# Kernel tuning notes

Hardware: AMD Instinct MI355X
Metric: run time of the kernel (lower is better)

Reference implementation:

```python
import math
import jax, jax.numpy as jnp
from jax import lax

D_MODEL = 1024
BATCH = 32
SEQ = 256
DEPTH = 4
DEC_BATCH = 8
DEC_SEQ = 2048

GRID_W = 64
N_EVEN = (DEPTH + 1) // 2
N_ODD = DEPTH // 2
N_DIR = 2
N_MOD = 6
D_FF = 4 * D_MODEL
EPS = 1e-6
POS_BASE = 10000.0
D_A = D_MODEL // 2
S5_GROUP = 16
G_A = D_A // S5_GROUP
P_A = 64
D_B = D_MODEL // 2
H_B = 4
DK_B = D_B // H_B
DV_B = D_B // H_B
CHUNK = 64
CONV_K = 4
CONV_LEFT = (CONV_K - 1) // 2
D_RNN = D_MODEL
LRU_BLOCKS = 4
LRU_BS = D_RNN // LRU_BLOCKS
LRU_C = 8.0
IN_EVEN = 2 * D_A + 4 * D_B + 2 * N_DIR * H_B
IN_ODD = 2 * D_RNN


def rms_norm(x, g):
    xf = x.astype(jnp.float32)
    y = xf * lax.rsqrt(jnp.mean(xf * xf, axis=-1, keepdims=True) + EPS)
    return y * g.astype(jnp.float32)


def modulate(h, shift, scale):
    return h * (1.0 + scale) + shift


def split_cols(x, sizes):
    out, start = [], 0
    for s in sizes:
        out.append(x[..., start:start + s])
        start += s
    return out


def l2norm(x):
    return x * lax.rsqrt(jnp.sum(x * x, axis=-1, keepdims=True) + EPS)


def grid_sincos(n_tokens):
    f32 = jnp.float32
    rows = n_tokens // GRID_W
    row = jnp.repeat(jnp.arange(rows, dtype=f32), GRID_W)
    col = jnp.tile(jnp.arange(GRID_W, dtype=f32), rows)
    n_freq = D_MODEL // 4
    omega = POS_BASE ** (-jnp.arange(n_freq, dtype=f32) / n_freq)
    ar = row[:, None] * omega
    ac = col[:, None] * omega
    return jnp.concatenate([jnp.sin(ar), jnp.cos(ar), jnp.sin(ac), jnp.cos(ac)], axis=-1)


def dwconv_centred(x, w, b):
    L = x.shape[1]
    xp = jnp.pad(x, ((0, 0), (CONV_LEFT, CONV_K - 1 - CONV_LEFT), (0, 0)))
    out = b.astype(jnp.float32)
    for j in range(CONV_K):
        out = out + xp[:, j:j + L] * w[j].astype(jnp.float32)
    return out


def _real_combine(l, r):
    a_l, b_l = l
    a_r, b_r = r
    return a_l * a_r, a_r * b_l + b_r


def linear_scan(a, b, h0, reverse):
    a_cum, h = lax.associative_scan(_real_combine, (a, b), axis=1, reverse=reverse)
    h = h + a_cum * h0[:, None]
    final = h[:, 0] if reverse else h[:, -1]
    return h, final


def _complex_combine(l, r):
    ar_l, ai_l, br_l, bi_l = l
    ar_r, ai_r, br_r, bi_r = r
    return (ar_l * ar_r - ai_l * ai_r,
            ar_l * ai_r + ai_l * ar_r,
            ar_r * br_l - ai_r * bi_l + br_r,
            ar_r * bi_l + ai_r * br_l + bi_r)


def complex_scan(a_re, a_im, b_re, b_im, h0_re, h0_im, reverse):
    A_re, A_im, h_re, h_im = lax.associative_scan(
        _complex_combine, (a_re, a_im, b_re, b_im), axis=1, reverse=reverse)
    h0r = h0_re[:, None]
    h0i = h0_im[:, None]
    h_re = h_re + A_re * h0r - A_im * h0i
    h_im = h_im + A_re * h0i + A_im * h0r
    if reverse:
        return h_re, h_im, h_re[:, 0], h_im[:, 0]
    return h_re, h_im, h_re[:, -1], h_im[:, -1]


def s5_mixer(u, z, lam_re, lam_im, log_dt, b_re, b_im, c_re, c_im, d_skip, h0_re, h0_im):
    f32 = jnp.float32
    bsz, L, _ = u.shape
    uf = u.astype(f32)
    ug = uf.reshape(bsz, L, G_A, S5_GROUP)
    bu_re = jnp.einsum('blgc,gpc->blgp', ug, b_re.astype(f32))
    bu_im = jnp.einsum('blgc,gpc->blgp', ug, b_im.astype(f32))
    y = uf * d_skip.astype(f32)
    finals_re, finals_im = [], []
    for d in range(N_DIR):
        lr = lam_re[d].astype(f32)
        li = lam_im[d].astype(f32)
        dt = jnp.exp(log_dt[d].astype(f32))[:, None]
        mag = jnp.exp(lr * dt)
        ar = mag * jnp.cos(li * dt)
        ai = mag * jnp.sin(li * dt)
        den = lr * lr + li * li
        fr = ((ar - 1.0) * lr + ai * li) / den
        fi = (ai * lr - (ar - 1.0) * li) / den
        br = fr * bu_re - fi * bu_im
        bi = fr * bu_im + fi * bu_re
        shape = br.shape
        h_re, h_im, f_re, f_im = complex_scan(
            jnp.broadcast_to(ar, shape), jnp.broadcast_to(ai, shape), br, bi,
            h0_re[:, d].astype(f32), h0_im[:, d].astype(f32), reverse=(d == 1))
        y = y + (jnp.einsum('blgp,gcp->blgc', h_re, c_re.astype(f32))
                 - jnp.einsum('blgp,gcp->blgc', h_im, c_im.astype(f32))).reshape(bsz, L, D_A)
        finals_re.append(f_re)
        finals_im.append(f_im)
    out = jax.nn.gelu(y) * jax.nn.sigmoid(z.astype(f32))
    return out, jnp.stack(finals_re, axis=1), jnp.stack(finals_im, axis=1)


def gated_delta_chunked(q, k, v, beta, g, S0):
    bsz, L, H, _ = q.shape
    dv = v.shape[-1]
    n = L // CHUNK

    def to_chunks(t):
        return t.reshape(bsz, n, CHUNK, H, -1).transpose(1, 0, 3, 2, 4)

    qc, kc, vc = to_chunks(q), to_chunks(k), to_chunks(v)
    bc = beta.reshape(bsz, n, CHUNK, H).transpose(1, 0, 3, 2)
    gc = jnp.cumsum(g.reshape(bsz, n, CHUNK, H).transpose(1, 0, 3, 2), axis=-1)
    idx = jnp.arange(CHUNK)
    incl = idx[:, None] >= idx[None, :]
    strict = idx[:, None] > idx[None, :]
    decay = jnp.exp(jnp.where(incl, gc[..., :, None] - gc[..., None, :], -jnp.inf))
    kb = kc * bc[..., None]
    vb = vc * bc[..., None]
    lmat = jnp.where(strict, jnp.einsum('nbhcd,nbhed->nbhce', kb, kc) * decay, 0.0)
    a_mat = lmat + jnp.eye(CHUNK, dtype=lmat.dtype)
    rhs = jnp.concatenate([vb, kb * jnp.exp(gc)[..., None]], axis=-1)
    sol = lax.linalg.triangular_solve(a_mat, rhs, left_side=True, lower=True, unit_diagonal=True)
    u_c, w_c = sol[..., :dv], sol[..., dv:]
    qk = jnp.where(incl, jnp.einsum('nbhcd,nbhed->nbhce', qc, kc) * decay, 0.0)

    def step(S, xs):
        q_i, k_i, u_i, w_i, g_i, qk_i = xs
        v_new = u_i - jnp.einsum('bhck,bhkv->bhcv', w_i, S)
        o_i = (jnp.einsum('bhck,bhkv->bhcv', q_i * jnp.exp(g_i)[..., None], S)
               + jnp.einsum('bhce,bhev->bhcv', qk_i, v_new))
        g_last = g_i[..., -1:]
        S = (S * jnp.exp(g_last)[..., None]
             + jnp.einsum('bhck,bhcv->bhkv', k_i * jnp.exp(g_last - g_i)[..., None], v_new))
        return S, o_i

    S_fin, o = lax.scan(step, S0, (qc, kc, u_c, w_c, gc, qk))
    o = o.transpose(1, 0, 3, 2, 4).reshape(bsz, L, H, dv)
    return o, S_fin


def gdn_mixer(q, k, v, z, a_raw, b_raw, conv_w, conv_b, a_log, dt_bias, o_norm, S0):
    f32 = jnp.float32
    bsz, L, _ = q.shape
    qkv = jax.nn.silu(dwconv_centred(jnp.concatenate([q, k, v], axis=-1).astype(f32), conv_w, conv_b))
    qh, kh, vh = split_cols(qkv, (D_B, D_B, D_B))
    qh = l2norm(qh.reshape(bsz, L, H_B, DK_B)) * (DK_B ** -0.5)
    kh = l2norm(kh.reshape(bsz, L, H_B, DK_B))
    vh = vh.reshape(bsz, L, H_B, DV_B)
    a_raw = a_raw.astype(f32).reshape(bsz, L, N_DIR, H_B)
    b_raw = b_raw.astype(f32).reshape(bsz, L, N_DIR, H_B)
    o = 0.0
    finals = []
    for d in range(N_DIR):
        beta = jax.nn.sigmoid(b_raw[:, :, d])
        g = -jnp.exp(a_log[d].astype(f32)) * jax.nn.softplus(a_raw[:, :, d] + dt_bias[d].astype(f32))
        s0 = S0[:, d].astype(f32)
        if d == 0:
            o_d, s_d = gated_delta_chunked(qh, kh, vh, beta, g, s0)
        else:
            rev = lambda t: jnp.flip(t, axis=1)
            o_d, s_d = gated_delta_chunked(rev(qh), rev(kh), rev(vh), rev(beta), rev(g), s0)
            o_d = rev(o_d)
        o = o + o_d
        finals.append(s_d)
    o = rms_norm(o, o_norm) * jax.nn.silu(z.astype(f32).reshape(bsz, L, H_B, DV_B))
    return o.reshape(bsz, L, D_B), jnp.stack(finals, axis=1)


def rglru_mixer(xb, yb, conv_w, conv_b, w_r, b_r, w_i, b_i, lam, h0):
    f32 = jnp.float32
    bsz, L, _ = xb.shape
    x = dwconv_centred(xb.astype(f32), conv_w, conv_b)
    xblk = x.reshape(bsz, L, LRU_BLOCKS, LRU_BS)
    h_sum = 0.0
    finals = []
    for d in range(N_DIR):
        r = jax.nn.sigmoid(jnp.einsum('blni,nij->blnj', xblk, w_r[d].astype(f32)).reshape(bsz, L, D_RNN)
                           + b_r[d].astype(f32))
        i = jax.nn.sigmoid(jnp.einsum('blni,nij->blnj', xblk, w_i[d].astype(f32)).reshape(bsz, L, D_RNN)
                           + b_i[d].astype(f32))
        log_a = -LRU_C * r * jax.nn.softplus(-lam[d].astype(f32))
        a = jnp.exp(log_a)
        b = jnp.sqrt(-jnp.expm1(2.0 * log_a)) * (i * x)
        h, h_fin = linear_scan(a, b, h0[:, d].astype(f32), reverse=(d == 1))
        h_sum = h_sum + h
        finals.append(h_fin)
    return h_sum * jax.nn.gelu(yb.astype(f32)), jnp.stack(finals, axis=1)


def trunk(x, mod, s5_re0, s5_im0, delta0, lru0, p):
    dtype = x.dtype
    fin_re, fin_im, fin_delta, fin_lru = [], [], [], []
    for l in range(DEPTH):
        sh_m, sc_m, gt_m, sh_f, sc_f, gt_f = jnp.split(mod[l][:, None, :], N_MOD, axis=-1)
        h = modulate(rms_norm(x, p['norm_mix_pre'][l]), sh_m, sc_m)
        if l % 2 == 0:
            e = l // 2
            u_a, z_a, q, k, v, z_b, a_raw, b_raw = split_cols(
                h @ p['w_in_even'][e], (D_A, D_A, D_B, D_B, D_B, D_B, N_DIR * H_B, N_DIR * H_B))
            y_a, f_re, f_im = s5_mixer(u_a, z_a, p['s5_lam_re'][e], p['s5_lam_im'][e], p['s5_log_dt'][e],
                                       p['s5_b_re'][e], p['s5_b_im'][e], p['s5_c_re'][e], p['s5_c_im'][e],
# ... rest of the reference not shown
```

## Files before the change

### kernel.hip

```cpp
#include <hip/hip_runtime.h>
#include <hip/hip_cooperative_groups.h>
#include <cstdio>
#include <cstdint>
namespace cg = cooperative_groups;
__device__ __forceinline__ int bid_fresh() { int t = blockIdx.x; asm volatile("" : "+s"(t)); return t; }
__device__ __forceinline__ int grid_fresh() { int t = gridDim.x; asm volatile("" : "+s"(t)); return t; }
__device__ __forceinline__ int tid_fresh(int w) { asm volatile("" : "+s"(w)); int l; asm volatile("v_mbcnt_lo_u32_b32 %0, -1, 0\n\tv_mbcnt_hi_u32_b32 %0, -1, %0" : "=v"(l)); return w * 64 + l; }

namespace pg8 {
#define PG8_LAS __attribute__((address_space(3)))
typedef unsigned short bf16_t;
typedef short bf16x8 __attribute__((ext_vector_type(8)));
typedef float f32x4 __attribute__((ext_vector_type(4)));
typedef unsigned u32x4 __attribute__((ext_vector_type(4)));
typedef unsigned u32x2 __attribute__((ext_vector_type(2)));
constexpr int BM = 256, BK = 64, HALF = 128, HTB = HALF * BK * 2, STAGE_BYTES = 8 * HTB, NXCD = 8, WGM = 8;

__host__ __device__ __forceinline__ int lds_byte(int r, int c) { const int st = (r >> 4) * 2 + (c >> 5), rr = r & 15, cc = c & 31, ob = rr * 64 + cc * 2; return st * 1024 + (ob ^ (((ob >> 9) & 1) << 5)); }
__host__ __device__ __forceinline__ void stage_rc(int b, int& R, int& C) { const int st = b / 1024, sb = b % 1024, swz = sb ^ (((sb >> 9) & 1) << 5); R = (st >> 1) * 16 + swz / 64; C = (st & 1) * 32 + (swz % 64) / 2; }
__host__ __device__ __forceinline__ int perm32(int rho) { const int n = rho >> 4, i = rho & 15; return 8 * (i >> 2) + 4 * n + (i & 3); }

struct Unit { int pm, pn; };
struct Gemm { const bf16_t* A; const bf16_t* Bt; int M, N, K, lda, ablk, ashift; };

struct StaticOrder {
    int nM, nN, nwg, G, c;
    __host__ __device__ void init(int M, int N, int G_, int c_) { nM = M / BM; nN = N / BM; nwg = nM * nN; G = G_; c = c_; }
    __host__ __device__ bool next(int i, Unit& u) const {
        const long L = (long)i * G + c; if (L >= nwg) return false;
        int wgid = (int)L; { const int q = nwg / NXCD, r = nwg % NXCD, xcd = wgid % NXCD, off = wgid / NXCD; wgid = (xcd < r ? xcd * (q + 1) : r * (q + 1) + (xcd - r) * q) + off; }
        const int nig = WGM * nN, gid = wgid / nig, fm = gid * WGM, gsz = (nM - fm) < WGM ? (nM - fm) : WGM;
        u.pm = fm + ((wgid % nig) % gsz); u.pn = (wgid % nig) / gsz; return true;
    }
};
__device__ __forceinline__ unsigned cvt_pk_bf16(float lo, float hi) { unsigned r; asm volatile("v_cvt_pk_bf16_f32 %0, %1, %2" : "=v"(r) : "v"(lo), "v"(hi)); return r; }

template <class Epi>
__device__ __forceinline__ void gemm_phase(int wid0, PG8_LAS unsigned char* lds, const Gemm g, const StaticOrder& S, const Epi& E) {
    const int tid = tid_fresh(wid0), wid = __builtin_amdgcn_readfirstlane(tid >> 6), lane = tid & 63, wr = wid >> 2, wc = wid & 3, fr = lane & 15, fq = lane >> 4;
    const int K = g.K, nt = K / BK, lda = g.lda;
    unsigned voffA[2], voffB[2];
#pragma unroll
    for (int i = 0; i < 2; ++i) { int R, C; stage_rc(tid * 16 + i * 8192, R, C); const int Rb = (R & ~31) + perm32(R & 31);
        voffA[i] = (unsigned)(R * lda + C) * 2u; voffB[i] = (unsigned)(Rb * K + C) * 2u; }
    const size_t kstep = (size_t)(BK * 2);
    const size_t hstepA = (size_t)HALF * lda * 2, hstepB = (size_t)HALF * K * 2;
    const size_t tstepA = 2 * hstepA, tstepB = 2 * hstepB;
    const unsigned ldsw = (unsigned)wid * 1024u;
    const int aoff = lds_byte(wr * 64 + fr, fq * 8), boff = lds_byte(wc * 32 + fr, fq * 8);
#define PG8_ACOL(pn) (g.ablk ? (size_t)((((pn) >> g.ashift) & 3) * 512) : (size_t)0)
#define PG8_SA(b, h) (((b) * 2 + (h)) * HTB)
#define PG8_SB(b, h) ((4 + (b) * 2 + (h)) * HTB)
#define PG8_STAGE(bufoff, gbase, voff) do { _Pragma("unroll") for (int _i = 0; _i < 2; ++_i) \
        __builtin_amdgcn_global_load_lds((const unsigned*)((const char*)(gbase) + (voff)[_i]), (PG8_LAS unsigned*)(lds + (bufoff) + ldsw + _i * 8192), 16, 0, 0); } while (0)
#define PG8_LDA(dst, b, h) do { _Pragma("unroll") for (int m = 0; m < 4; ++m) _Pragma("unroll") for (int k = 0; k < 2; ++k) dst[m][k] = *(const PG8_LAS bf16x8*)(lds + PG8_SA(b, h) + aoff + m * 2048 + k * 1024); } while (0)
#define PG8_LDB(dst, b, h) do { _Pragma("unroll") for (int n = 0; n < 2; ++n) _Pragma("unroll") for (int k = 0; k < 2; ++k) dst[n][k] = *(const PG8_LAS bf16x8*)(lds + PG8_SB(b, h) + boff + n * 2048 + k * 1024); } while (0)
#define PG8_MMA(ai, bj, At, Bt) do { __builtin_amdgcn_s_setprio(1); _Pragma("unroll") for (int m = 0; m < 4; ++m) _Pragma("unroll") for (int n = 0; n < 2; ++n) _Pragma("unroll") for (int k = 0; k < 2; ++k) \
        acc[ai][bj][m][n] = __builtin_amdgcn_mfma_f32_16x16x32_bf16(Bt[n][k], At[m][k], acc[ai][bj][m][n], 0, 0, 0); __builtin_amdgcn_s_setprio(0); } while (0)
#define PG8_WAIT_V(n) asm volatile("s_waitcnt vmcnt(" #n ")" ::: "memory")
#define PG8_WAIT_L(n) asm volatile("s_waitcnt lgkmcnt(" #n ")" ::: "memory")
#define PG8_BAR __builtin_amdgcn_s_barrier()
#define PG8_SCHED __builtin_amdgcn_sched_barrier(0)
    Unit cur, nxt; int ui = 0;
    if (!S.next(0, cur)) return;
    f32x4 acc[2][2][4][2];
#pragma unroll
    for (int a = 0; a < 2; ++a)
#pragma unroll
        for (int b = 0; b < 2; ++b)
#pragma unroll
            for (int m = 0; m < 4; ++m)
#pragma unroll
                for (int n = 0; n < 2; ++n) acc[a][b][m][n] = (f32x4){0.f, 0.f, 0.f, 0.f};
    bf16x8 At[4][2], B0[2][2], B1[2][2];
    const char* cA = (const char*)g.A + (size_t)cur.pm * tstepA + PG8_ACOL(cur.pn); const char* cB = (const char*)g.Bt + (size_t)cur.pn * tstepB;
    PG8_STAGE(PG8_SB(0, 0), cB, voffB); PG8_STAGE(PG8_SA(0, 0), cA, voffA); PG8_STAGE(PG8_SB(0, 1), cB + hstepB, voffB); PG8_STAGE(PG8_SA(0, 1), cA + hstepA, voffA);
    if (wr == 1) PG8_BAR;
    PG8_WAIT_V(4); PG8_BAR;
    PG8_STAGE(PG8_SB(1, 0), cB + kstep, voffB); PG8_STAGE(PG8_SA(1, 0), cA + kstep, voffA); PG8_STAGE(PG8_SB(1, 1), cB + hstepB + kstep, voffB);
    PG8_WAIT_V(6); PG8_BAR;
    for (;;) {
        const bool has_next = S.next(ui + 1, nxt);
        const char* nA = has_next ? (const char*)g.A + (size_t)nxt.pm * tstepA + PG8_ACOL(nxt.pn) : cA; const char* nB = has_next ? (const char*)g.Bt + (size_t)nxt.pn * tstepB : cB;
        for (int t = 0; t < nt; t += 2) {
            const bool last = (t == nt - 2);
            const char* a1 = cA + (size_t)(t + 1) * kstep;
            const char* a2 = last ? nA : cA + (size_t)(t + 2) * kstep; const char* b2 = last ? nB : cB + (size_t)(t + 2) * kstep;
            const char* a3 = a2 + kstep; const char* b3 = b2 + kstep;
            PG8_LDB(B0, 0, 0); PG8_SCHED; PG8_LDA(At, 0, 0); PG8_STAGE(PG8_SA(1, 1), a1 + hstepA, voffA);
            PG8_WAIT_L(8); PG8_BAR; PG8_WAIT_L(0); PG8_MMA(0, 0, At, B0); PG8_BAR; PG8_SCHED;
            PG8_LDB(B1, 0, 1); PG8_STAGE(PG8_SB(0, 0), b2, voffB);
            PG8_BAR; PG8_WAIT_L(0); PG8_MMA(0, 1, At, B1); PG8_BAR;
            PG8_LDA(At, 0, 1); PG8_STAGE(PG8_SA(0, 0), a2, voffA);
            PG8_BAR; PG8_WAIT_L(0); PG8_MMA(1, 0, At, B0); PG8_BAR; PG8_SCHED;
            PG8_STAGE(PG8_SB(0, 1), b2 + hstepB, voffB);
            PG8_WAIT_V(6); PG8_BAR; PG8_MMA(1, 1, At, B1); PG8_BAR;
            PG8_LDB(B0, 1, 0); PG8_SCHED; PG8_LDA(At, 1, 0); PG8_STAGE(PG8_SA(0, 1), a2 + hstepA, voffA);
            PG8_WAIT_L(8); PG8_BAR; PG8_WAIT_L(0); PG8_MMA(0, 0, At, B0); PG8_BAR; PG8_SCHED;
            PG8_LDB(B1, 1, 1); PG8_STAGE(PG8_SB(1, 0), b3, voffB);
            PG8_BAR; PG8_WAIT_L(0); PG8_MMA(0, 1, At, B1); PG8_BAR;
            PG8_LDA(At, 1, 1); PG8_STAGE(PG8_SA(1, 0), a3, voffA);
            PG8_BAR; PG8_WAIT_L(0); PG8_MMA(1, 0, At, B0); PG8_BAR; PG8_SCHED;
            PG8_STAGE(PG8_SB(1, 1), b3 + hstepB, voffB);
            PG8_WAIT_V(6); PG8_BAR; PG8_MMA(1, 1, At, B1); PG8_BAR;
        }
        E(acc, cur, wr, wc, fr, fq);
        if (!has_next) break;
#pragma unroll
        for (int a = 0; a < 2; ++a)
#pragma unroll
            for (int b = 0; b < 2; ++b)
#pragma unroll
                for (int m = 0; m < 4; ++m)
#pragma unroll
                    for (int n = 0; n < 2; ++n) acc[a][b][m][n] = (f32x4){0.f, 0.f, 0.f, 0.f};
        cur = nxt; cA = nA; cB = nB; ++ui;
    }
    PG8_WAIT_V(0);
    if (wr == 0) PG8_BAR;
    PG8_BAR;
#undef PG8_ACOL
#undef PG8_SA
#undef PG8_SB
#undef PG8_STAGE
#undef PG8_LDA
#undef PG8_LDB
#undef PG8_MMA
#undef PG8_WAIT_V
#undef PG8_WAIT_L
#undef PG8_BAR
#undef PG8_SCHED
}
}
#define LAS __attribute__((address_space(3)))
typedef unsigned short bf16;
typedef short bf16x8 __attribute__((ext_vector_type(8)));
typedef float f32x4 __attribute__((ext_vector_type(4)));
typedef unsigned u32x4 __attribute__((ext_vector_type(4)));
typedef unsigned u32x2 __attribute__((ext_vector_type(2)));
constexpr int DM = 1024, MT = 24576, MCTX = 8192, LCTX = 256, LLAT = 2048, NWAVES = 8, NTHR = 512;
constexpr int NPROJ_E = 3072, NB_E = 3328, IN_EVEN_LD = 3088;
constexpr float EPSF = 1e-6f;
constexpr size_t MiB = 1u << 20;
constexpr size_t WS_MOD = 0, MOD_BYTES = 4 * 9 * 6144 * 4, WS_S5F = 1 * MiB, WS_AB = 3 * MiB, WS_W1T = 5 * MiB, WS_W2T = 37 * MiB, WS_WINE = 69 * MiB,
                 WS_WOUTE = 82 * MiB, WS_WINO = 86 * MiB, WS_WOUTO = 94 * MiB, WS_WG = 98 * MiB, WS_H = 102 * MiB, WS_BIG = 150 * MiB, WS_YBUF = 294 * MiB,
                 WS_GATES = 246 * MiB, WS_MIX = 342 * MiB, WS_END = 390 * MiB;
constexpr int LDS_BYTES = 147456;
constexpr size_t OUT_S5RE = 25165824, OUT_S5IM = OUT_S5RE + 262144, OUT_DELTA = OUT_S5IM + 262144, OUT_LRU = OUT_DELTA + 8388608;

struct Params { const float* in[40]; float* out; unsigned char* ws; };
enum { I_XP = 0, I_XS, I_S5RE, I_S5IM, I_SDELTA, I_SLRU, I_C, I_CCTX, I_WADA, I_BADA, I_NMIXPRE, I_NMIXPOST, I_NMLPPRE, I_NMLPPOST, I_WMLPIN, I_WMLPOUT, I_WINE, I_WOUTE,
       I_LAMRE, I_LAMIM, I_LOGDT, I_BRE, I_BIM, I_CRE, I_CIM, I_S5D, I_GCONVW, I_GCONVB, I_GALOG, I_GDTB, I_GONORM, I_WINO, I_WOUTO, I_LCONVW, I_LCONVB, I_LWR, I_LBR, I_LWI, I_LBI, I_LLAM };

typedef __bf16 bf2_t __attribute__((ext_vector_type(2)));
typedef float f2_t __attribute__((ext_vector_type(2)));
__device__ __forceinline__ unsigned pk2(float lo, float hi) { const bf2_t v = __builtin_convertvector((f2_t){lo, hi}, bf2_t); return __builtin_bit_cast(unsigned, v); }
__device__ __forceinline__ unsigned f2bf(float f) { return pk2(f, f) & 0xffffu; }
__device__ __forceinline__ float bflo(unsigned w) { return __builtin_bit_cast(float, w << 16); }
__device__ __forceinline__ float bfhi(unsigned w) { return __builtin_bit_cast(float, w & 0xffff0000u); }
__device__ __forceinline__ float bf2f(bf16 b) { return __builtin_bit_cast(float, (unsigned)b << 16); }
__device__ __forceinline__ float sigmoidf_(float x) { return __builtin_amdgcn_rcpf(1.0f + __expf(-x)); }
__device__ __forceinline__ float siluf_(float x) { return x * sigmoidf_(x); }
__device__ __forceinline__ float softplusf_(float x) { return fmaxf(x, 0.f) + __logf(1.0f + __expf(-fabsf(x))); }
__device__ __forceinline__ float geluf_(float x) { const float y = 0.7978845608028654f * (x + 0.044715f * x * x * x); const float t = 1.0f - 2.0f * __builtin_amdgcn_rcpf(__expf(2.0f * y) + 1.0f); return 0.5f * x * (1.0f + t); }
__device__ __forceinline__ float shfl_i(float v, int srclane) { return __builtin_bit_cast(float, __builtin_amdgcn_ds_bpermute(srclane << 2, __builtin_bit_cast(int, v))); }
__device__ __forceinline__ float wave_sum(float v, int lane) {
#pragma unroll
    for (int o = 1; o < 64; o <<= 1) v += shfl_i(v, lane ^ o);
    return v;
}
#define LDS_WAIT() asm volatile("s_waitcnt lgkmcnt(0)" ::: "memory")
#define WAVE_SYNC() do { asm volatile("s_waitcnt lgkmcnt(0)" ::: "memory"); __builtin_amdgcn_wave_barrier(); } while (0)
__device__ __forceinline__ f32x4 mfma16(bf16x8 a, bf16x8 b, f32x4 c) { return __builtin_amdgcn_mfma_f32_16x16x32_bf16(a, b, c, 0, 0, 0); }

// ... 148 lines not shown
#pragma unroll
            for (int j = 0; j < 4; ++j) { x[j] = *(const f32x4*)(X + (size_t)m * DM + lane * 4 + 256 * j); ov[j] = *(const u32x2*)(obuf + (size_t)m * DM + lane * 4 + 256 * j); }
#pragma unroll
            for (int j = 0; j < 4; ++j) { const float a = bflo(ov[j].x), b = bfhi(ov[j].x), c = bflo(ov[j].y), d = bfhi(ov[j].y); ss += (a * a + b * b) + (c * c + d * d); }
            const float rs = rsqrtf(wave_sum(ss, lane) * (1.0f / DM) + EPSF);
#pragma unroll
            for (int j = 0; j < 4; ++j) { const f32x4 g4 = *(const f32x4*)(gpost + lane * 4 + 256 * j), gt = *(const f32x4*)(mr + goff + lane * 4 + 256 * j);
                f32x4 o4 = (f32x4){bflo(ov[j].x), bfhi(ov[j].x), bflo(ov[j].y), bfhi(ov[j].y)};
                x[j] += gt * (o4 * rs * g4); }
        }
#pragma unroll
        for (int j = 0; j < 4; ++j) *(f32x4*)(X + (size_t)m * DM + lane * 4 + 256 * j) = x[j];
        if (has_next) {
            float ss = 0.f;
#pragma unroll
            for (int j = 0; j < 4; ++j) ss += (x[j][0] * x[j][0] + x[j][1] * x[j][1]) + (x[j][2] * x[j][2] + x[j][3] * x[j][3]);
            const float rs = rsqrtf(wave_sum(ss, lane) * (1.0f / DM) + EPSF);
#pragma unroll
            for (int j = 0; j < 4; ++j) { const f32x4 g4 = *(const f32x4*)(gpre + lane * 4 + 256 * j), sh = *(const f32x4*)(ms + soff + lane * 4 + 256 * j), sc = *(const f32x4*)(ms + soff + 1024 + lane * 4 + 256 * j);
                const f32x4 h4 = (x[j] * rs * g4) * (sc + 1.0f) + sh;
                u32x2 w; w.x = pk2(h4[0], h4[1]); w.y = pk2(h4[2], h4[3]);
                *(u32x2*)(H + (size_t)m * DM + lane * 4 + 256 * j) = w; }
        }
    }
}

using pg8::Unit;
template <int ACT  > struct EpiBf16 {
    bf16* O; int ldc; float* AB;
    __device__ __forceinline__ void operator()(const f32x4 (&acc)[2][2][4][2], const Unit& u, int wr, int wc, int fr, int fq) const {
        const int row0 = u.pm * 256 + wr * 64 + fr, col0 = u.pn * 256 + wc * 32 + 8 * fq;
        if (AB && u.pn * 256 >= ldc) {
            if (wc == 0 && fq < 2) {
#pragma unroll
                for (int ai = 0; ai < 2; ++ai)
#pragma unroll
                    for (int m = 0; m < 4; ++m) { float* p = AB + (size_t)(row0 + ai * 128 + m * 16) * 16 + 8 * fq; *(f32x4*)p = acc[ai][0][m][0]; *(f32x4*)(p + 4) = acc[ai][0][m][1]; }
            }
            return;
        }
#pragma unroll
        for (int ai = 0; ai < 2; ++ai)
#pragma unroll
            for (int m = 0; m < 4; ++m) { bf16* rowp = O + (size_t)(row0 + ai * 128 + m * 16) * ldc + col0;
#pragma unroll
                for (int bj = 0; bj < 2; ++bj) { f32x4 v0 = acc[ai][bj][m][0], v1 = acc[ai][bj][m][1];
                    if (ACT == 1) {
#pragma unroll
                        for (int j = 0; j < 4; ++j) { const float a = fmaxf(v0[j], 0.f), b = fmaxf(v1[j], 0.f); v0[j] = a * a; v1[j] = b * b; } }
                    u32x4 w; w.x = pk2(v0[0], v0[1]); w.y = pk2(v0[2], v0[3]); w.z = pk2(v1[0], v1[1]); w.w = pk2(v1[2], v1[3]);
                    *(u32x4*)(rowp + bj * 128) = w; } }
    }
};
struct EpiGates {
    unsigned* G; const bf16* X; const float* br; const float* bi; const float* lam;
    __device__ __forceinline__ void operator()(const f32x4 (&acc)[2][2][4][2], const Unit& u, int wr, int wc, int fr, int fq) const {
        const int row0 = u.pm * 256 + wr * 64 + fr, ch0 = u.pn * 128 + wc * 32 + 8 * fq;
#pragma unroll
        for (int n = 0; n < 2; ++n) {
            const f32x4 vbr = *(const f32x4*)(br + ch0 + 4 * n), vbi = *(const f32x4*)(bi + ch0 + 4 * n), l4 = *(const f32x4*)(lam + ch0 + 4 * n);
            f32x4 vsp;
#pragma unroll
            for (int e = 0; e < 4; ++e) vsp[e] = -8.0f * softplusf_(-l4[e]);
#pragma unroll
            for (int ai = 0; ai < 2; ++ai)
#pragma unroll
                for (int m = 0; m < 4; ++m) { const size_t row = (size_t)(row0 + ai * 128 + m * 16);
                    const u32x2 xv = *(const u32x2*)(X + row * DM + ch0 + 4 * n);
                    const float xs[4] = {bflo(xv.x), bfhi(xv.x), bflo(xv.y), bfhi(xv.y)};
                    u32x4 w;
#pragma unroll
                    for (int e = 0; e < 4; ++e) { const float r = sigmoidf_(acc[ai][0][m][n][e] + vbr[e]), ig = sigmoidf_(acc[ai][1][m][n][e] + vbi[e]);
                        const float la = r * vsp[e]; const float a_ = __expf(la); const float b = __builtin_amdgcn_sqrtf(fmaxf(1.0f - a_ * a_, 0.f)) * ig * xs[e];
                        w[e] = pk2(la * 1.4426950408889634f, b); }
                    *(u32x4*)(G + row * DM + ch0 + 4 * n) = w; }
        }
    }
};
constexpr int S5_WLDS = 12800, BU_P = 132, HS_P = 136;
struct S5Dir { float ar, ai; bf16x8 Bf[8]; };
__device__ __forceinline__ void s5_dir_setup(const Params& P, int e, int d, int g, int lane, float& ar, float& ai, bf16x8 (&Bf)[8], bool needB) {
    const int quad = lane >> 4, l15 = lane & 15;
    const float dt = __expf(P.in[I_LOGDT][(e * 2 + d) * 32 + g]);
    const float lr = P.in[I_LAMRE][((e * 2 + d) * 32 + g) * 64 + lane], li = P.in[I_LAMIM][((e * 2 + d) * 32 + g) * 64 + lane];
    const float mag = expf(lr * dt); ar = mag * cosf(li * dt); ai = mag * sinf(li * dt);
    const float den = lr * lr + li * li;
    const float fr = ((ar - 1.0f) * lr + ai * li) / den, fi = (ai * lr - (ar - 1.0f) * li) / den;
    if (needB) {
#pragma unroll
        for (int nt = 0; nt < 8; ++nt) { const int col = 16 * nt + l15, p = col & 63;
            const float frp = shfl_i(fr, p), fip = shfl_i(fi, p);
            bf16x8 v = (bf16x8){0, 0, 0, 0, 0, 0, 0, 0};
            if (quad < 2) { const float* bre = P.in[I_BRE] + ((size_t)(e * 32 + g) * 64 + p) * 16 + quad * 8; const float* bim = P.in[I_BIM] + ((size_t)(e * 32 + g) * 64 + p) * 16 + quad * 8;
#pragma unroll
                for (int j = 0; j < 8; ++j) { const float br = bre[j], bi = bim[j]; const float val = (nt < 4) ? (frp * br - fip * bi) : (frp * bi + fip * br); v[j] = (short)f2bf(val); } }
            Bf[nt] = v; }
    }
}
__device__ __forceinline__ void s5_c_setup(const Params& P, int e, int g, int lane, bf16x8 (&Cf)[4]) {
    const int quad = lane >> 4, l15 = lane & 15;
#pragma unroll
    for (int ks = 0; ks < 4; ++ks) { const int col0 = 32 * ks + quad * 8; const bool im = col0 >= 64;
        const float* src = (im ? P.in[I_CIM] : P.in[I_CRE]) + ((size_t)(e * 32 + g) * 16 + l15) * 64 + (col0 & 63);
        bf16x8 v;
#pragma unroll
        for (int j = 0; j < 8; ++j) v[j] = (short)f2bf(im ? -src[j] : src[j]);
// ... 301 lines not shown
        for (int t = bid; t < 384; t += G) { const int wt = t * 8 + wave; s5_task_main(P, lds + wave * S5_WLDS, lane, e, wt >> 5, wt & 31); }
    }
}
__device__ __forceinline__ void phase_fin_even(int wid0, const Params& P, LAS unsigned char* lds, int e) {
    const int tid = tid_fresh(wid0), lane = tid & 63, wave = tid >> 6;
    const int gw = bid_fresh() * NWAVES + wave, NGW = grid_fresh() * NWAVES;
    for (int wt = gw; wt < 2048; wt += NGW) s5_task_corr(P, lds + wave * S5_WLDS, lane, e, wt >> 5, wt & 31);
    const bf16* proj = (const bf16*)(P.ws + WS_BIG); const bf16* Of = (const bf16*)(P.ws + WS_H); const bf16* Ob = Of + (size_t)MT * 512; bf16* mixout = (bf16*)(P.ws + WS_MIX);
    for (int m = gw; m < MT; m += NGW) {
        const u32x4 a = *(const u32x4*)(Of + (size_t)m * 512 + lane * 8), bq = *(const u32x4*)(Ob + (size_t)m * 512 + lane * 8), z = *(const u32x4*)(proj + (size_t)m * NPROJ_E + 2560 + lane * 8);
        float o[8]; float ss = 0.f;
#pragma unroll
        for (int j = 0; j < 4; ++j) { o[2 * j] = bflo(a[j]) + bflo(bq[j]); o[2 * j + 1] = bfhi(a[j]) + bfhi(bq[j]); ss += o[2 * j] * o[2 * j] + o[2 * j + 1] * o[2 * j + 1]; }
        ss += shfl_i(ss, lane ^ 1); ss += shfl_i(ss, lane ^ 2); ss += shfl_i(ss, lane ^ 4); ss += shfl_i(ss, lane ^ 8);
        const float rs = rsqrtf(ss * (1.0f / 128.0f) + EPSF);
        const float* gn = P.in[I_GONORM] + e * 128 + (lane & 15) * 8;
        unsigned pw[4];
#pragma unroll
        for (int j = 0; j < 4; ++j) { const float z0 = bflo(z[j]), z1 = bfhi(z[j]); pw[j] = pk2(o[2 * j] * rs * gn[2 * j] * siluf_(z0), o[2 * j + 1] * rs * gn[2 * j + 1] * siluf_(z1)); }
        *(u32x4*)(mixout + (size_t)m * DM + 512 + lane * 8) = (u32x4){pw[0], pw[1], pw[2], pw[3]};
    }
}

__device__ __forceinline__ void phase_conv_odd(int wid0, const Params& P, int o) {
    const int tid = tid_fresh(wid0), lane = tid & 63, wave = tid >> 6;
    const int gw = bid_fresh() * NWAVES + wave, NGW = grid_fresh() * NWAVES;
    const bf16* proj = (const bf16*)(P.ws + WS_BIG); bf16* cx = (bf16*)(P.ws + WS_H);
    const float* cw = P.in[I_LCONVW] + (size_t)o * 4 * 1024; const float* cb = P.in[I_LCONVB] + o * 1024;
    for (int m = gw; m < MT; m += NGW) {
        const int t = m < MCTX ? (m & 255) : ((m - MCTX) & 2047); const int L = m < MCTX ? LCTX : LLAT;
#pragma unroll
        for (int h2 = 0; h2 < 2; ++h2) { const int ch = lane * 8 + 512 * h2;
            float acc[8];
#pragma unroll
            for (int j = 0; j < 8; ++j) acc[j] = cb[ch + j];
#pragma unroll
            for (int k = 0; k < 4; ++k) { const int tt = t - 1 + k; if (tt >= 0 && tt < L) { const u32x4 v = *(const u32x4*)(proj + (size_t)(m - 1 + k) * 2048 + ch);
#pragma unroll
                    for (int j = 0; j < 4; ++j) { acc[2 * j] += cw[k * 1024 + ch + 2 * j] * bflo(v[j]); acc[2 * j + 1] += cw[k * 1024 + ch + 2 * j + 1] * bfhi(v[j]); } } }
            *(u32x4*)(cx + (size_t)m * DM + ch) = (u32x4){pk2(acc[0], acc[1]), pk2(acc[2], acc[3]), pk2(acc[4], acc[5]), pk2(acc[6], acc[7])}; }
    }
}
__device__ __forceinline__ void phase_lru_scan(int wid0, const Params& P, int o, int d) {
    const int tid = tid_fresh(wid0), lane = tid & 63, wave = tid >> 6;
    const int gw = bid_fresh() * NWAVES + wave, NGW = grid_fresh() * NWAVES;
    const unsigned* G = (const unsigned*)(P.ws + WS_GATES); const bf16* proj = (const bf16*)(P.ws + WS_BIG); bf16* mixout = (bf16*)(P.ws + WS_MIX);
    for (int task = gw; task < 640; task += NGW) {
        int s, cg_;
        if (task < 128) { s = 32 + (task >> 4); cg_ = task & 15; } else { s = (task - 128) >> 4; cg_ = (task - 128) & 15; }
        const bool lat = s >= 32; const int b = lat ? s - 32 : s; const int L = lat ? LLAT : LCTX; const int m0 = lat ? MCTX + b * LLAT : s * LCTX;
        const int ch = cg_ * 64 + lane;
        float h = lat ? P.in[I_SLRU][(((size_t)b * 2 + o) * 2 + d) * 1024 + ch] : 0.f;
        if (d == 0) {
            for (int t0 = 0; t0 < L; t0 += 32) {
                unsigned gv[32];
#pragma unroll
                for (int i = 0; i < 32; ++i) gv[i] = G[(size_t)(m0 + t0 + i) * DM + ch];
#pragma unroll
                for (int i = 0; i < 32; ++i) { h = __builtin_amdgcn_exp2f(bflo(gv[i])) * h + bfhi(gv[i]); mixout[(size_t)(m0 + t0 + i) * DM + ch] = (bf16)f2bf(h); }
            }
        } else {
            for (int t0 = 0; t0 < L; t0 += 16) {
                unsigned gv[16]; bf16 pv[16], yv[16];
#pragma unroll
                for (int i = 0; i < 16; ++i) { const size_t m = (size_t)(m0 + L - 1 - (t0 + i)); gv[i] = G[m * DM + ch]; pv[i] = mixout[m * DM + ch]; yv[i] = proj[m * 2048 + 1024 + ch]; }
#pragma unroll
                for (int i = 0; i < 16; ++i) { const size_t m = (size_t)(m0 + L - 1 - (t0 + i));
                    h = __builtin_amdgcn_exp2f(bflo(gv[i])) * h + bfhi(gv[i]);
                    mixout[m * DM + ch] = (bf16)f2bf((bf2f(pv[i]) + h) * geluf_(bf2f(yv[i]))); }
            }
        }
        if (!lat) P.out[OUT_LRU + (((size_t)b * 2 + o) * 2 + d) * 1024 + ch] = h;
    }
}
#ifdef PROBE_DUP_GEMM
#define DUPG(x) GSYNC(); x
#else
#define DUPG(x)
#endif
typedef const __attribute__((address_space(4))) Params* KParams;
__device__ __forceinline__ Params load_params(KParams q) { Params r;
#pragma unroll
    for (int i = 0; i < 40; ++i) r.in[i] = q->in[i];
    r.out = q->out; r.ws = q->ws; return r; }
#define FRESH() const int G = grid_fresh(), bid = bid_fresh(); (void)G; (void)bid; KParams pk_ = (KParams)__builtin_amdgcn_kernarg_segment_ptr(); asm volatile("" : "+s"(pk_)); const Params P = load_params(pk_); unsigned char* ws = P.ws; \
    const float* mod = (const float*)(ws + WS_MOD); bf16* H = (bf16*)(ws + WS_H); bf16* BIG = (bf16*)(ws + WS_BIG); bf16* MIX = (bf16*)(ws + WS_MIX); (void)mod; (void)H; (void)BIG; (void)MIX;
#define GSYNC() do { KParams pb_ = (KParams)__builtin_amdgcn_kernarg_segment_ptr(); asm volatile("" : "+s"(pb_)); xcd_barrier(wid0, (unsigned*)(pb_->ws + WS_BAR), lds); } while (0)
__global__ void __launch_bounds__(NTHR, 2) fwd_kernel(Params Parg) {
    extern __shared__ __attribute__((aligned(16))) unsigned char lds_raw[];
    LAS unsigned char* lds = (LAS unsigned char*)lds_raw;
    cg::grid_group grid = cg::this_grid();
    const int wid0 = __builtin_amdgcn_readfirstlane(threadIdx.x >> 6);
    if (threadIdx.x < 4) ((LAS unsigned*)(lds + LDS_BARST))[threadIdx.x] = 0u;
    __syncthreads();
    if (threadIdx.x == 0) (void)xb_add((unsigned*)(Parg.ws + WS_BAR) + XB_XCNT(xb_xcc_id()), 1u);

    { FRESH(); phase_prologue(wid0, P, lds); }
    grid.sync();
#ifdef PROBE_DUP_PRO
    { FRESH(); phase_prologue(wid0, P, lds); }
    GSYNC();
#endif
    { FRESH(); phase_modreduce(wid0, P); }
    GSYNC();
#ifdef PROBE_SYNC
#pragma unroll 1
    for (int i = 0; i < 40; ++i) GSYNC();
#endif
#pragma unroll 1
    for (int l = 0; l < 4; ++l) {
        { FRESH(); const float* modl = mod + (size_t)l * 9 * 6144;
        phase_rownorm(wid0, P, l == 0, MIX, modl - 9 * 6144, 5 * 1024, P.in[I_NMLPPOST] + (l > 0 ? (l - 1) * 1024 : 0), 1, P.in[I_NMIXPRE] + l * 1024, modl, 0, H); }
        GSYNC();
        const int eo = l >> 1;
        {
            FRESH();
            pg8::Gemm g; pg8::StaticOrder S; EpiBf16<0> E;
            if ((l & 1) == 0) { g = pg8::Gemm{H, (const bf16*)(ws + WS_WINE) + (size_t)eo * NB_E * 1024, MT, NB_E, 1024, 1024, 0, 0}; E = EpiBf16<0>{BIG, NPROJ_E, (float*)(ws + WS_AB)}; }
            else { g = pg8::Gemm{H, (const bf16*)(ws + WS_WINO) + (size_t)eo * 2048 * 1024, MT, 2048, 1024, 1024, 0, 0}; E = EpiBf16<0>{BIG, 2048, nullptr}; }
            S.init(g.M, g.N, G, bid);
            pg8::gemm_phase(wid0, lds, g, S, E); DUPG(pg8::gemm_phase(wid0, lds, g, S, E);)
        }
        GSYNC();
        if ((l & 1) == 0) {
#ifdef PROBE_DUP_MIX
#pragma unroll 1
            for (int rep = 0; rep < 2; ++rep) { { FRESH(); phase_mix_even(wid0, P, lds, eo, rep == 0 ? 3 : PROBE_DUP_MIX); } GSYNC(); }
#else
            { FRESH(); phase_mix_even(wid0, P, lds, eo); }
            GSYNC();
#endif
            { FRESH(); phase_fin_even(wid0, P, lds, eo); }
            GSYNC();
        } else {
            { FRESH(); phase_conv_odd(wid0, P, eo); }
            GSYNC();
#ifdef PROBE_DUP_CONV
            { FRESH(); phase_conv_odd(wid0, P, eo); }
            GSYNC();
#endif
#pragma unroll 1
            for (int d = 0; d < 2; ++d) {
                { FRESH();
                pg8::Gemm g{H, (const bf16*)(ws + WS_WG) + (size_t)(eo * 2 + d) * 2048 * 256, MT, 2048, 256, 1024, 1, 1};
                EpiGates E{(unsigned*)(ws + WS_GATES), H, P.in[I_LBR] + (eo * 2 + d) * 1024, P.in[I_LBI] + (eo * 2 + d) * 1024, P.in[I_LLAM] + (eo * 2 + d) * 1024};
                pg8::StaticOrder S; S.init(g.M, g.N, G, bid);
                pg8::gemm_phase(wid0, lds, g, S, E); DUPG(pg8::gemm_phase(wid0, lds, g, S, E);) }
                GSYNC();
                { FRESH(); phase_lru_scan(wid0, P, eo, d); }
#ifdef PROBE_DUP_LRU0
                if (d == 0) { GSYNC(); FRESH(); phase_lru_scan(wid0, P, eo, d); }
#endif
                GSYNC();
            }
        }
        {
            FRESH();
            pg8::Gemm g{MIX, (const bf16*)(ws + ((l & 1) ? WS_WOUTO : WS_WOUTE)) + (size_t)eo * 1024 * 1024, MT, 1024, 1024, 1024, 0, 0};
            EpiBf16<0> E{BIG, 1024, nullptr}; pg8::StaticOrder S; S.init(g.M, g.N, G, bid);
            pg8::gemm_phase(wid0, lds, g, S, E); DUPG(pg8::gemm_phase(wid0, lds, g, S, E);)
        }
        GSYNC();
        { FRESH(); const float* modl = mod + (size_t)l * 9 * 6144;
        phase_rownorm(wid0, P, 0, BIG, modl, 2 * 1024, P.in[I_NMIXPOST] + l * 1024, 1, P.in[I_NMLPPRE] + l * 1024, modl, 3 * 1024, H); }
        GSYNC();
        {
            FRESH();
            pg8::Gemm g{H, (const bf16*)(ws + WS_W1T) + (size_t)l * 4096 * 1024, MT, 4096, 1024, 1024, 0, 0};
            EpiBf16<1> E{BIG, 4096, nullptr}; pg8::StaticOrder S; S.init(g.M, g.N, G, bid);
            pg8::gemm_phase(wid0, lds, g, S, E); DUPG(pg8::gemm_phase(wid0, lds, g, S, E);)
        }
        GSYNC();
        {
            FRESH();
            pg8::Gemm g{BIG, (const bf16*)(ws + WS_W2T) + (size_t)l * 1024 * 4096, MT, 1024, 4096, 4096, 0, 0};
            EpiBf16<0> E{MIX, 1024, nullptr}; pg8::StaticOrder S; S.init(g.M, g.N, G, bid);
            pg8::gemm_phase(wid0, lds, g, S, E); DUPG(pg8::gemm_phase(wid0, lds, g, S, E);)
        }
        GSYNC();
    }
    { FRESH();
    phase_rownorm(wid0, P, 0, MIX, mod + (size_t)3 * 9 * 6144, 5 * 1024, P.in[I_NMLPPOST] + 3 * 1024, 0, P.in[I_NMIXPRE], mod, 0, H); }
}

extern "C" void kernel_launch(void* const* d_in, const int* in_sizes, int n_in, void* d_out, int out_size, void* d_ws, size_t ws_size, hipStream_t stream) {
    static int grid = 0;
    if (grid == 0) {
        if (n_in != 40 || ws_size < WS_END) { fprintf(stderr, "kernel_launch: expected 40 inputs and >= %zu bytes of workspace (got %d, %zu)\n", (size_t)WS_END, n_in, ws_size); grid = -1; return; }
        int dev = 0, cus = 0, per_cu = 0;
        if (hipGetDevice(&dev) != hipSuccess || hipDeviceGetAttribute(&cus, hipDeviceAttributeMultiprocessorCount, dev) != hipSuccess) { grid = -1; return; }
        if (hipFuncSetAttribute((const void*)fwd_kernel, hipFuncAttributeMaxDynamicSharedMemorySize, LDS_BYTES) != hipSuccess) { fprintf(stderr, "kernel_launch: hipFuncSetAttribute failed\n"); grid = -1; return; }
        if (hipOccupancyMaxActiveBlocksPerMultiprocessor(&per_cu, (const void*)fwd_kernel, NTHR, LDS_BYTES) != hipSuccess || per_cu < 1) per_cu = 1;
        (void)hipGetLastError();
        grid = cus * per_cu; if (grid > 256) grid = 256;
    }
    if (grid < 0) return;
    (void)hipMemsetAsync((char*)d_ws + WS_BAR, 0, 16384, stream);
    Params p{};
    for (int i = 0; i < 40; ++i) p.in[i] = (const float*)d_in[i];
    p.out = (float*)d_out; p.ws = (unsigned char*)d_ws;
    void* args[] = {&p};
    hipError_t e = hipLaunchCooperativeKernel((const void*)fwd_kernel, dim3(grid), dim3(NTHR), args, LDS_BYTES, stream);
    if (e != hipSuccess) fprintf(stderr, "cooperative launch failed: %s (grid %d)\n", hipGetErrorString(e), grid);
}
```

Before: 5.497 ms.

## Double-buffer RG-LRU scan loads, add unused split-K GEMM path, tweak first sync

The RG-LRU scan now double-buffers its per-chunk loads, fetching the next 32 (forward) or 16 (backward) timesteps while the current chunk is computed, to hide global-memory latency in the serial recurrence. The GEMM descriptor gains a separate B leading dimension and a k-split mode with a matching split epilogue, but every call site passes ksplit=0, so that path stays inactive. The cooperative grid.sync after the prologue is replaced by a conditional grid.sync plus the custom barrier. Risks are higher register pressure in the scan and unclear barrier semantics, since grid.sync inside a branch that only some blocks take could hang.

```diff
diff --git a/kernel.hip b/kernel.hip
--- a/kernel.hip
+++ b/kernel.hip
@@ -21,7 +21,7 @@
 __host__ __device__ __forceinline__ int perm32(int rho) { const int n = rho >> 4, i = rho & 15; return 8 * (i >> 2) + 4 * n + (i & 3); }
 
 struct Unit { int pm, pn; };
-struct Gemm { const bf16_t* A; const bf16_t* Bt; int M, N, K, lda, ablk, ashift; };
+struct Gemm { const bf16_t* A; const bf16_t* Bt; int M, N, K, lda, ablk, ashift, ldb, ksplit; };
 
 struct StaticOrder {
     int nM, nN, nwg, G, c;
@@ -38,17 +38,18 @@
 template <class Epi>
 __device__ __forceinline__ void gemm_phase(int wid0, PG8_LAS unsigned char* lds, const Gemm g, const StaticOrder& S, const Epi& E) {
     const int tid = tid_fresh(wid0), wid = __builtin_amdgcn_readfirstlane(tid >> 6), lane = tid & 63, wr = wid >> 2, wc = wid & 3, fr = lane & 15, fq = lane >> 4;
-    const int K = g.K, nt = K / BK, lda = g.lda;
+    const int K = g.K, nt = K / BK, lda = g.lda, ldb = g.ldb;
     unsigned voffA[2], voffB[2];
 #pragma unroll
     for (int i = 0; i < 2; ++i) { int R, C; stage_rc(tid * 16 + i * 8192, R, C); const int Rb = (R & ~31) + perm32(R & 31);
-        voffA[i] = (unsigned)(R * lda + C) * 2u; voffB[i] = (unsigned)(Rb * K + C) * 2u; }
+        voffA[i] = (unsigned)(R * lda + C) * 2u; voffB[i] = (unsigned)(Rb * ldb + C) * 2u; }
     const size_t kstep = (size_t)(BK * 2);
-    const size_t hstepA = (size_t)HALF * lda * 2, hstepB = (size_t)HALF * K * 2;
+    const size_t hstepA = (size_t)HALF * lda * 2, hstepB = (size_t)HALF * ldb * 2;
     const size_t tstepA = 2 * hstepA, tstepB = 2 * hstepB;
     const unsigned ldsw = (unsigned)wid * 1024u;
     const int aoff = lds_byte(wr * 64 + fr, fq * 8), boff = lds_byte(wc * 32 + fr, fq * 8);
-#define PG8_ACOL(pn) (g.ablk ? (size_t)((((pn) >> g.ashift) & 3) * 512) : (size_t)0)
+#define PG8_ACOL(pn) (g.ablk ? (size_t)((((pn) >> g.ashift) & 3) * 512) : (g.ksplit ? (size_t)((pn) & 1) * (size_t)K * 2 : (size_t)0))
+#define PG8_BOFF(pn) (g.ksplit ? (size_t)((pn) >> 1) * tstepB + (size_t)((pn) & 1) * (size_t)K * 2 : (size_t)(pn) * tstepB)
 #define PG8_SA(b, h) (((b) * 2 + (h)) * HTB)
 #define PG8_SB(b, h) ((4 + (b) * 2 + (h)) * HTB)
 #define PG8_STAGE(bufoff, gbase, voff) do { _Pragma("unroll") for (int _i = 0; _i < 2; ++_i) \
@@ -73,7 +74,7 @@
 #pragma unroll
                 for (int n = 0; n < 2; ++n) acc[a][b][m][n] = (f32x4){0.f, 0.f, 0.f, 0.f};
     bf16x8 At[4][2], B0[2][2], B1[2][2];
-    const char* cA = (const char*)g.A + (size_t)cur.pm * tstepA + PG8_ACOL(cur.pn); const char* cB = (const char*)g.Bt + (size_t)cur.pn * tstepB;
+    const char* cA = (const char*)g.A + (size_t)cur.pm * tstepA + PG8_ACOL(cur.pn); const char* cB = (const char*)g.Bt + PG8_BOFF(cur.pn);
     PG8_STAGE(PG8_SB(0, 0), cB, voffB); PG8_STAGE(PG8_SA(0, 0), cA, voffA); PG8_STAGE(PG8_SB(0, 1), cB + hstepB, voffB); PG8_STAGE(PG8_SA(0, 1), cA + hstepA, voffA);
     if (wr == 1) PG8_BAR;
     PG8_WAIT_V(4); PG8_BAR;
@@ -81,7 +82,7 @@
     PG8_WAIT_V(6); PG8_BAR;
     for (;;) {
         const bool has_next = S.next(ui + 1, nxt);
-        const char* nA = has_next ? (const char*)g.A + (size_t)nxt.pm * tstepA + PG8_ACOL(nxt.pn) : cA; const char* nB = has_next ? (const char*)g.Bt + (size_t)nxt.pn * tstepB : cB;
+        const char* nA = has_next ? (const char*)g.A + (size_t)nxt.pm * tstepA + PG8_ACOL(nxt.pn) : cA; const char* nB = has_next ? (const char*)g.Bt + PG8_BOFF(nxt.pn) : cB;
         for (int t = 0; t < nt; t += 2) {
             const bool last = (t == nt - 2);
             const char* a1 = cA + (size_t)(t + 1) * kstep;
@@ -120,6 +121,7 @@
     if (wr == 0) PG8_BAR;
     PG8_BAR;
 #undef PG8_ACOL
+#undef PG8_BOFF
 #undef PG8_SA
 #undef PG8_SB
 #undef PG8_STAGE
@@ -374,6 +376,20 @@
                     *(u32x4*)(rowp + bj * 128) = w; } }
     }
 };
+struct EpiSplit {
+    bf16* O0; long stride;
+    __device__ __forceinline__ void operator()(const f32x4 (&acc)[2][2][4][2], const Unit& u, int wr, int wc, int fr, int fq) const {
+        const int row0 = u.pm * 256 + wr * 64 + fr, col0 = (u.pn >> 1) * 256 + wc * 32 + 8 * fq; bf16* O = O0 + (long)(u.pn & 1) * stride;
+#pragma unroll
+        for (int ai = 0; ai < 2; ++ai)
+#pragma unroll
+            for (int m = 0; m < 4; ++m) { bf16* rowp = O + (size_t)(row0 + ai * 128 + m * 16) * DM + col0;
+#pragma unroll
+                for (int bj = 0; bj < 2; ++bj) { const f32x4 v0 = acc[ai][bj][m][0], v1 = acc[ai][bj][m][1];
+                    u32x4 w; w.x = pk2(v0[0], v0[1]); w.y = pk2(v0[2], v0[3]); w.z = pk2(v1[0], v1[1]); w.w = pk2(v1[2], v1[3]);
+                    *(u32x4*)(rowp + bj * 128) = w; } }
+    }
+};
 struct EpiGates {
     unsigned* G; const bf16* X; const float* br; const float* bi; const float* lam;
     __device__ __forceinline__ void operator()(const f32x4 (&acc)[2][2][4][2], const Unit& u, int wr, int wc, int fr, int fq) const {
@@ -781,22 +797,27 @@
         const int ch = cg_ * 64 + lane;
         float h = lat ? P.in[I_SLRU][(((size_t)b * 2 + o) * 2 + d) * 1024 + ch] : 0.f;
         if (d == 0) {
-            for (int t0 = 0; t0 < L; t0 += 32) {
-                unsigned gv[32];
-#pragma unroll
-                for (int i = 0; i < 32; ++i) gv[i] = G[(size_t)(m0 + t0 + i) * DM + ch];
-#pragma unroll
-                for (int i = 0; i < 32; ++i) { h = __builtin_amdgcn_exp2f(bflo(gv[i])) * h + bfhi(gv[i]); mixout[(size_t)(m0 + t0 + i) * DM + ch] = (bf16)f2bf(h); }
+            unsigned ga[32], gb[32];
+#define LRU_LD0(dst, tt) _Pragma("unroll") for (int i = 0; i < 32; ++i) dst[i] = G[(size_t)(m0 + (tt) + i) * DM + ch]
+#define LRU_CP0(src, tt) _Pragma("unroll") for (int i = 0; i < 32; ++i) { h = __builtin_amdgcn_exp2f(bflo(src[i])) * h + bfhi(src[i]); mixout[(size_t)(m0 + (tt) + i) * DM + ch] = (bf16)f2bf(h); }
+            LRU_LD0(ga, 0);
+            for (int t0 = 0; t0 < L; t0 += 64) {
+                LRU_LD0(gb, t0 + 32);
+                LRU_CP0(ga, t0);
+                if (t0 + 64 < L) { LRU_LD0(ga, t0 + 64); }
+                LRU_CP0(gb, t0 + 32);
             }
         } else {
-            for (int t0 = 0; t0 < L; t0 += 16) {
-                unsigned gv[16]; bf16 pv[16], yv[16];
-#pragma unroll
-                for (int i = 0; i < 16; ++i) { const size_t m = (size_t)(m0 + L - 1 - (t0 + i)); gv[i] = G[m * DM + ch]; pv[i] = mixout[m * DM + ch]; yv[i] = proj[m * 2048 + 1024 + ch]; }
-#pragma unroll
-                for (int i = 0; i < 16; ++i) { const size_t m = (size_t)(m0 + L - 1 - (t0 + i));
-                    h = __builtin_amdgcn_exp2f(bflo(gv[i])) * h + bfhi(gv[i]);
-                    mixout[m * DM + ch] = (bf16)f2bf((bf2f(pv[i]) + h) * geluf_(bf2f(yv[i]))); }
+            unsigned ga[16], gb[16]; bf16 pa[16], pb[16], ya[16], yb[16];
+#define LRU_LD1(g_, p_, y_, tt) _Pragma("unroll") for (int i = 0; i < 16; ++i) { const size_t m = (size_t)(m0 + L - 1 - ((tt) + i)); g_[i] = G[m * DM + ch]; p_[i] = mixout[m * DM + ch]; y_[i] = proj[m * 2048 + 1024 + ch]; }
+#define LRU_CP1(g_, p_, y_, tt) _Pragma("unroll") for (int i = 0; i < 16; ++i) { const size_t m = (size_t)(m0 + L - 1 - ((tt) + i)); \
+                h = __builtin_amdgcn_exp2f(bflo(g_[i])) * h + bfhi(g_[i]); mixout[m * DM + ch] = (bf16)f2bf((bf2f(p_[i]) + h) * geluf_(bf2f(y_[i]))); }
+            LRU_LD1(ga, pa, ya, 0);
+            for (int t0 = 0; t0 < L; t0 += 32) {
+                LRU_LD1(gb, pb, yb, t0 + 16);
+                LRU_CP1(ga, pa, ya, t0);
+                if (t0 + 32 < L) { LRU_LD1(ga, pa, ya, t0 + 32); }
+                LRU_CP1(gb, pb, yb, t0 + 16);
             }
         }
         if (!lat) P.out[OUT_LRU + (((size_t)b * 2 + o) * 2 + d) * 1024 + ch] = h;
@@ -825,7 +846,8 @@
     if (threadIdx.x == 0) (void)xb_add((unsigned*)(Parg.ws + WS_BAR) + XB_XCNT(xb_xcc_id()), 1u);
 
     { FRESH(); phase_prologue(wid0, P, lds); }
-    grid.sync();
+    if (grid_fresh() == 0) grid.sync();
+    GSYNC();
 #ifdef PROBE_DUP_PRO
     { FRESH(); phase_prologue(wid0, P, lds); }
     GSYNC();
@@ -845,8 +867,8 @@
         {
             FRESH();
             pg8::Gemm g; pg8::StaticOrder S; EpiBf16<0> E;
-            if ((l & 1) == 0) { g = pg8::Gemm{H, (const bf16*)(ws + WS_WINE) + (size_t)eo * NB_E * 1024, MT, NB_E, 1024, 1024, 0, 0}; E = EpiBf16<0>{BIG, NPROJ_E, (float*)(ws + WS_AB)}; }
-            else { g = pg8::Gemm{H, (const bf16*)(ws + WS_WINO) + (size_t)eo * 2048 * 1024, MT, 2048, 1024, 1024, 0, 0}; E = EpiBf16<0>{BIG, 2048, nullptr}; }
+            if ((l & 1) == 0) { g = pg8::Gemm{H, (const bf16*)(ws + WS_WINE) + (size_t)eo * NB_E * 1024, MT, NB_E, 1024, 1024, 0, 0, 1024, 0}; E = EpiBf16<0>{BIG, NPROJ_E, (float*)(ws + WS_AB)}; }
+            else { g = pg8::Gemm{H, (const bf16*)(ws + WS_WINO) + (size_t)eo * 2048 * 1024, MT, 2048, 1024, 1024, 0, 0, 1024, 0}; E = EpiBf16<0>{BIG, 2048, nullptr}; }
             S.init(g.M, g.N, G, bid);
             pg8::gemm_phase(wid0, lds, g, S, E); DUPG(pg8::gemm_phase(wid0, lds, g, S, E);)
         }
@@ -871,7 +893,7 @@
 #pragma unroll 1
             for (int d = 0; d < 2; ++d) {
                 { FRESH();
-                pg8::Gemm g{H, (const bf16*)(ws + WS_WG) + (size_t)(eo * 2 + d) * 2048 * 256, MT, 2048, 256, 1024, 1, 1};
+                pg8::Gemm g{H, (const bf16*)(ws + WS_WG) + (size_t)(eo * 2 + d) * 2048 * 256, MT, 2048, 256, 1024, 1, 1, 256, 0};
                 EpiGates E{(unsigned*)(ws + WS_GATES), H, P.in[I_LBR] + (eo * 2 + d) * 1024, P.in[I_LBI] + (eo * 2 + d) * 1024, P.in[I_LLAM] + (eo * 2 + d) * 1024};
                 pg8::StaticOrder S; S.init(g.M, g.N, G, bid);
                 pg8::gemm_phase(wid0, lds, g, S, E); DUPG(pg8::gemm_phase(wid0, lds, g, S, E);) }
@@ -885,7 +907,7 @@
         }
         {
             FRESH();
-            pg8::Gemm g{MIX, (const bf16*)(ws + ((l & 1) ? WS_WOUTO : WS_WOUTE)) + (size_t)eo * 1024 * 1024, MT, 1024, 1024, 1024, 0, 0};
+            pg8::Gemm g{MIX, (const bf16*)(ws + ((l & 1) ? WS_WOUTO : WS_WOUTE)) + (size_t)eo * 1024 * 1024, MT, 1024, 1024, 1024, 0, 0, 1024, 0};
             EpiBf16<0> E{BIG, 1024, nullptr}; pg8::StaticOrder S; S.init(g.M, g.N, G, bid);
             pg8::gemm_phase(wid0, lds, g, S, E); DUPG(pg8::gemm_phase(wid0, lds, g, S, E);)
         }
@@ -895,14 +917,14 @@
         GSYNC();
         {
             FRESH();
-            pg8::Gemm g{H, (const bf16*)(ws + WS_W1T) + (size_t)l * 4096 * 1024, MT, 4096, 1024, 1024, 0, 0};
+            pg8::Gemm g{H, (const bf16*)(ws + WS_W1T) + (size_t)l * 4096 * 1024, MT, 4096, 1024, 1024, 0, 0, 1024, 0};
             EpiBf16<1> E{BIG, 4096, nullptr}; pg8::StaticOrder S; S.init(g.M, g.N, G, bid);
             pg8::gemm_phase(wid0, lds, g, S, E); DUPG(pg8::gemm_phase(wid0, lds, g, S, E);)
         }
         GSYNC();
         {
             FRESH();
-            pg8::Gemm g{BIG, (const bf16*)(ws + WS_W2T) + (size_t)l * 1024 * 4096, MT, 1024, 4096, 4096, 0, 0};
+            pg8::Gemm g{BIG, (const bf16*)(ws + WS_W2T) + (size_t)l * 1024 * 4096, MT, 1024, 4096, 4096, 0, 0, 4096, 0};
             EpiBf16<0> E{MIX, 1024, nullptr}; pg8::StaticOrder S; S.init(g.M, g.N, G, bid);
             pg8::gemm_phase(wid0, lds, g, S, E); DUPG(pg8::gemm_phase(wid0, lds, g, S, E);)
         }
```

Result: no change. 5.432 ms (-1.2%).
